# Kernel tuning notes

Hardware: AMD Instinct MI355X
Metric: run time of the kernel (lower is better)

Reference implementation:

```python
import jax
import jax.numpy as jnp
from jax import lax
import numpy as np

D_MODEL = 1024
BATCH = 2
SEQ = 16384
DEPTH = 2

GRID_W = 64
CTX_LEN = 256

FNET_GROUPS = 4
FNET_GROUP_DIM = 128
FNET_WIDTH = FNET_GROUPS * FNET_GROUP_DIM

NA_HEADS = 8
NA_HEAD_DIM = 64
NA_WIDTH = NA_HEADS * NA_HEAD_DIM
NA_KH = 8
NA_KW = 16
NA_SCALE = NA_HEAD_DIM ** -0.5

MLA_HEADS = 8
MLA_Q_LORA = 256
MLA_KV_LORA = 128
MLA_NOPE_DIM = 64
MLA_ROPE_DIM = 32
MLA_V_DIM = 64
MLA_WIDTH = MLA_HEADS * MLA_V_DIM
MLA_SCALE = (MLA_NOPE_DIM + MLA_ROPE_DIM) ** -0.5
ATTN_BLOCK = 128
ROPE_BASE = 10000.0

N_BRANCH = 3
BRANCH_DIM = 512

FFN_HIDDEN = -(-8 * D_MODEL // (3 * 256)) * 256

NORM_EPS = 1e-5
DEEPNORM_ALPHA = (2 * DEPTH) ** 0.25
DEEPNORM_BETA = (8 * DEPTH) ** -0.25

IN_SIZES = (FNET_WIDTH, NA_WIDTH, NA_WIDTH, NA_WIDTH, MLA_Q_LORA, MLA_KV_LORA, MLA_ROPE_DIM, N_BRANCH * D_MODEL)
IN_DIM = int(sum(IN_SIZES))
IN_OFFSETS = [int(v) for v in np.cumsum(IN_SIZES)[:-1]]


def layer_norm(x, g, b):
    xf = x.astype(jnp.float32)
    mu = jnp.mean(xf, axis=-1, keepdims=True)
    var = jnp.mean(jnp.square(xf - mu), axis=-1, keepdims=True)
    y = (xf - mu) * lax.rsqrt(var + NORM_EPS) * g.astype(jnp.float32) + b.astype(jnp.float32)
    return y.astype(x.dtype)


def rms_norm(x, g):
    xf = x.astype(jnp.float32)
    y = xf * lax.rsqrt(jnp.mean(jnp.square(xf), axis=-1, keepdims=True) + NORM_EPS) * g.astype(jnp.float32)
    return y.astype(x.dtype)


def rope_tables(n):
    t = jnp.arange(n, dtype=jnp.int32)
    rows = (t // GRID_W).astype(jnp.float32)
    cols = (t % GRID_W).astype(jnp.float32)
    n_freq = MLA_ROPE_DIM // 4
    inv_freq = ROPE_BASE ** (-jnp.arange(n_freq, dtype=jnp.float32) / n_freq)
    ang = jnp.concatenate([rows[:, None] * inv_freq, cols[:, None] * inv_freq], axis=-1)
    return jnp.cos(ang), jnp.sin(ang)


def axial_rope(x, cos, sin):
    xf = x.astype(jnp.float32)
    half = x.shape[-1] // 2
    x1, x2 = xf[..., :half], xf[..., half:]
    return jnp.concatenate([x1 * cos - x2 * sin, x2 * cos + x1 * sin], axis=-1).astype(x.dtype)


def split_heads(z, n_heads):
    b, n, w = z.shape
    return z.reshape(b, n, n_heads, w // n_heads)


def fourier_mix(z):
    b, n, _ = z.shape
    zg = z.reshape(b, n, FNET_GROUPS, FNET_GROUP_DIM).astype(jnp.float32)
    y = jnp.fft.fft2(zg, axes=(1, 3), norm='ortho').real
    return y.reshape(b, n, FNET_WIDTH).astype(z.dtype)


def softmax_attend(q, k, v, scale):
    s = jnp.einsum('bqhd,bkhd->bhqk', q, k, preferred_element_type=jnp.float32) * scale
    p = jax.nn.softmax(s, axis=-1).astype(v.dtype)
    return jnp.einsum('bhqk,bkhd->bqhd', p, v)


def blocked_attend(q, k, v, scale):
    b, n, h, dq = q.shape
    qb = q.reshape(b, n // ATTN_BLOCK, ATTN_BLOCK, h, dq).transpose(1, 0, 2, 3, 4)
    out = lax.map(lambda qi: softmax_attend(qi, k, v, scale), qb)
    return out.transpose(1, 0, 2, 3, 4).reshape(b, n, h, v.shape[-1])


def neighbourhood_attention(q, k, v, k_ctx, v_ctx, rpb, n_rows):
    b, n, h, dh = q.shape
    kh = min(NA_KH, n_rows)
    kw = NA_KW
    qg = q.reshape(b, n_rows, GRID_W, h, dh).transpose(1, 0, 2, 3, 4)
    kg = k.reshape(b, n_rows, GRID_W, h, dh)
    vg = v.reshape(b, n_rows, GRID_W, h, dh)
    cols = jnp.arange(GRID_W, dtype=jnp.int32)
    col_start = jnp.clip(cols - kw // 2, 0, GRID_W - kw)
    col_idx = col_start[:, None] + jnp.arange(kw, dtype=jnp.int32)
    dc = col_idx - cols[:, None] + (NA_KW - 1)
    rpb_c = rpb.astype(jnp.float32)[:, :, dc]
    n_loc = kh * kw

    def row_fn(args):
        r, q_r = args
        rs = jnp.clip(r - kh // 2, 0, n_rows - kh)
        k_rows = lax.dynamic_slice_in_dim(kg, rs, kh, axis=1)
        v_rows = lax.dynamic_slice_in_dim(vg, rs, kh, axis=1)
        k_win = k_rows[:, :, col_idx]
        v_win = v_rows[:, :, col_idx]
        dr = rs + jnp.arange(kh, dtype=jnp.int32) - r + (NA_KH - 1)
        bias = jnp.take(rpb_c, dr, axis=1).transpose(0, 2, 1, 3)
        s_loc = jnp.einsum('bwhd,bkwjhd->bhwkj', q_r, k_win, preferred_element_type=jnp.float32) * NA_SCALE + bias[None]
        s_ctx = jnp.einsum('bwhd,bchd->bhwc', q_r, k_ctx, preferred_element_type=jnp.float32) * NA_SCALE
        s = jnp.concatenate([s_loc.reshape(b, h, GRID_W, n_loc), s_ctx], axis=-1)
        p = jax.nn.softmax(s, axis=-1).astype(v.dtype)
        p_loc = p[..., :n_loc].reshape(b, h, GRID_W, kh, kw)
        p_ctx = p[..., n_loc:]
        return (jnp.einsum('bhwkj,bkwjhd->bwhd', p_loc, v_win)
                + jnp.einsum('bhwc,bchd->bwhd', p_ctx, v_ctx))

    out = lax.map(row_fn, (jnp.arange(n_rows, dtype=jnp.int32), qg))
    return out.transpose(1, 0, 2, 3, 4).reshape(b, n, h * dh)


def mla_queries(cq, g_q, w_uq, w_qr, rope):
    b, n, _ = cq.shape
    cq = rms_norm(cq, g_q)
    q_nope = (cq @ w_uq).reshape(b, n, MLA_HEADS, MLA_NOPE_DIM)
    q_rope = (cq @ w_qr).reshape(b, n, MLA_HEADS, MLA_ROPE_DIM)
    if rope is not None:
        q_rope = axial_rope(q_rope, rope[0][:, None, :], rope[1][:, None, :])
    return jnp.concatenate([q_nope, q_rope], axis=-1)


def mla_keys_values(ckv, kr, g_kv, w_uk, w_uv, rope):
    b, n, _ = ckv.shape
    ckv = rms_norm(ckv, g_kv)
    k_nope = (ckv @ w_uk).reshape(b, n, MLA_HEADS, MLA_NOPE_DIM)
    v = (ckv @ w_uv).reshape(b, n, MLA_HEADS, MLA_V_DIM)
    if rope is not None:
        kr = axial_rope(kr, rope[0], rope[1])
    k_rope = jnp.broadcast_to(kr[:, :, None, :], (b, n, MLA_HEADS, MLA_ROPE_DIM))
    return jnp.concatenate([k_nope, k_rope], axis=-1), v


def merge_branches(ys, g, w_branch, w_out):
    b, n, _ = g.shape
    y = jnp.stack(ys, axis=2)
    proj = jnp.einsum('bngi,gio->bngo', y, w_branch)
    gate = jax.nn.sigmoid(g.reshape(b, n, N_BRANCH, D_MODEL).astype(jnp.float32)).astype(proj.dtype)
    return jnp.sum(gate * proj, axis=2) @ w_out


def mixer(h, hc, lp, rope, n_rows, need_ctx):
    b, n, _ = h.shape
    f, nq, nk, nv, cq, ckv, kr, g = jnp.split(h @ lp['w_in'], IN_OFFSETS, axis=-1)
    fc, nqc, nkc, nvc, cqc, ckvc, krc, gc = jnp.split(hc @ lp['w_in'], IN_OFFSETS, axis=-1)
    na_kc, na_vc = split_heads(nkc, NA_HEADS), split_heads(nvc, NA_HEADS)
    mla_kc, mla_vc = mla_keys_values(ckvc, krc, lp['g_kv'], lp['w_uk'], lp['w_uv'], None)
    y_f = fourier_mix(f)
    y_na = neighbourhood_attention(split_heads(nq, NA_HEADS), split_heads(nk, NA_HEADS), split_heads(nv, NA_HEADS),
                                   na_kc, na_vc, lp['rpb'], n_rows)
    mla_k, mla_v = mla_keys_values(ckv, kr, lp['g_kv'], lp['w_uk'], lp['w_uv'], rope)
    mla_q = mla_queries(cq, lp['g_q'], lp['w_uq'], lp['w_qr'], rope)
    y_mla = blocked_attend(mla_q, jnp.concatenate([mla_kc, mla_k], axis=1),
                           jnp.concatenate([mla_vc, mla_v], axis=1), MLA_SCALE).reshape(b, n, MLA_WIDTH)
    out = merge_branches([y_f, y_na, y_mla], g, lp['w_branch'], lp['w_out'])
    if not need_ctx:
        return out, None
    n_ctx = hc.shape[1]
    yc_f = fourier_mix(fc)
    yc_na = softmax_attend(split_heads(nqc, NA_HEADS), na_kc, na_vc, NA_SCALE).reshape(b, n_ctx, NA_WIDTH)
    mla_qc = mla_queries(cqc, lp['g_q'], lp['w_uq'], lp['w_qr'], None)
    yc_mla = softmax_attend(mla_qc, mla_kc, mla_vc, MLA_SCALE).reshape(b, n_ctx, MLA_WIDTH)
    out_c = merge_branches([yc_f, yc_na, yc_mla], gc, lp['w_branch'], lp['w_out'])
    return out, out_c


def swiglu(h, w_gate, w_up, w_down):
    return (jax.nn.silu(h @ w_gate) * (h @ w_up)) @ w_down


def setup_inputs(seed: int = 0) -> dict:
    key = jax.random.key(seed)
    ks = jax.random.split(key, 32)

    def nrm(k, shape, scale):
        return jax.random.normal(k, shape, dtype=jnp.float32) * scale

    L, D, F = DEPTH, D_MODEL, FFN_HIDDEN
    return {
        'x': nrm(ks[0], (BATCH, SEQ, D), 1.0),
        'c': nrm(ks[1], (BATCH, D), 1.0),
        'ctx': nrm(ks[2], (BATCH, CTX_LEN, D), 1.0),
        'c_ctx': nrm(ks[3], (D,), 1.0),
        'ln_in_g': 1.0 + nrm(ks[4], (D,), 0.02),
        'ln_in_b': nrm(ks[5], (D,), 0.02),
        'w_mod': nrm(ks[6], (L, D, 6 * D), 0.1 * D ** -0.5),
        'b_mod': nrm(ks[7], (L, 6 * D), 0.02),
        'w_in': nrm(ks[8], (L, D, IN_DIM), D ** -0.5),
        'mla_q_norm_g': 1.0 + nrm(ks[9], (L, MLA_Q_LORA), 0.02),
        'mla_kv_norm_g': 1.0 + nrm(ks[10], (L, MLA_KV_LORA), 0.02),
        'w_uq': nrm(ks[11], (L, MLA_Q_LORA, MLA_HEADS * MLA_NOPE_DIM), MLA_Q_LORA ** -0.5),
        'w_qr': nrm(ks[12], (L, MLA_Q_LORA, MLA_HEADS * MLA_ROPE_DIM), MLA_Q_LORA ** -0.5),
        'w_uk': nrm(ks[13], (L, MLA_KV_LORA, MLA_HEADS * MLA_NOPE_DIM), MLA_KV_LORA ** -0.5),
        'w_uv': nrm(ks[14], (L, MLA_KV_LORA, MLA_HEADS * MLA_V_DIM), MLA_KV_LORA ** -0.5),
        'na_rpb': nrm(ks[15], (L, NA_HEADS, 2 * NA_KH - 1, 2 * NA_KW - 1), 0.1),
        'w_branch': nrm(ks[16], (L, N_BRANCH, BRANCH_DIM, D), BRANCH_DIM ** -0.5),
        'w_out': nrm(ks[17], (L, D, D), DEEPNORM_BETA * D ** -0.5),
        'ln1_g': 1.0 + nrm(ks[18], (L, D), 0.02),
        'ln1_b': nrm(ks[19], (L, D), 0.02),
        'ln2_g': 1.0 + nrm(ks[20], (L, D), 0.02),
        'ln2_b': nrm(ks[21], (L, D), 0.02),
        'w_ffn_gate': nrm(ks[22], (L, D, F), D ** -0.5),
        'w_ffn_up': nrm(ks[23], (L, D, F), D ** -0.5),
        'w_ffn_down': nrm(ks[24], (L, F, D), DEEPNORM_BETA * F ** -0.5),
    }


def reference(x, c, ctx, c_ctx, ln_in_g, ln_in_b, w_mod, b_mod, w_in, mla_q_norm_g, mla_kv_norm_g,
              w_uq, w_qr, w_uk, w_uv, na_rpb, w_branch, w_out, ln1_g, ln1_b, ln2_g, ln2_b,
              w_ffn_gate, w_ffn_up, w_ffn_down):
    n = x.shape[1]
    n_rows = n // GRID_W
    rope = rope_tables(n)
    x_lat = layer_norm(x, ln_in_g, ln_in_b)
    x_ctx = layer_norm(ctx, ln_in_g, ln_in_b)
    silu_c = jax.nn.silu(c)
    silu_cc = jax.nn.silu(c_ctx)
    for l in range(DEPTH):
        last = l == DEPTH - 1
        lp = {'w_in': w_in[l], 'g_q': mla_q_norm_g[l], 'g_kv': mla_kv_norm_g[l], 'w_uq': w_uq[l],
# ... rest of the reference not shown
```

## Files before the change

kernel.hip:

```cpp
#include <hip/hip_runtime.h>
#include <hip/hip_cooperative_groups.h>
#include <stdint.h>
#include <cstdio>
namespace cg = cooperative_groups;

#ifndef COOP
#define COOP 1
#endif

typedef __attribute__((ext_vector_type(8))) short bf16x8;
typedef __attribute__((ext_vector_type(4))) short bf16x4;
typedef __attribute__((ext_vector_type(16))) float f32x16;
typedef unsigned short u16;
typedef __attribute__((ext_vector_type(4))) unsigned int u32x4;

constexpr int D = 1024;
constexpr int NBATCH = 2;
constexpr int SEQ = 16384;
constexpr int CTXL = 256;
constexpr int KPB = SEQ + CTXL;
constexpr int T = NBATCH * KPB;
constexpr int NRT = T / 128;
constexpr int FH = 2816;
constexpr int IN_DIM = 5536;
constexpr float LOG2E = 1.4426950408889634f;
constexpr float NA_SCALE_L2 = 0.125f * LOG2E;
constexpr float MLA_SCALE_L2 = 0.10206207261596575f * LOG2E;
constexpr float ALPHA = 1.4142135623730951f;
constexpr float EPS = 1e-5f;
constexpr float RS128 = 0.08838834764831845f;

constexpr size_t al256(size_t x) { return (x + 255) & ~(size_t)255; }
constexpr size_t O_WF = 0;
constexpr size_t O_WP = O_WF + (size_t)1024 * 1024 * 2;
constexpr size_t O_WG = O_WP + (size_t)2048 * 1024 * 2;
constexpr size_t O_WUQ = O_WG + (size_t)3072 * 1024 * 2;
constexpr size_t O_WUKV = O_WUQ + (size_t)768 * 256 * 2;
constexpr size_t O_WB = O_WUKV + (size_t)1024 * 128 * 2;
constexpr size_t O_WO = O_WB + (size_t)3 * 1024 * 512 * 2;
constexpr size_t O_WGU = O_WO + (size_t)1024 * 1024 * 2;
constexpr size_t O_WD = O_WGU + (size_t)5632 * 1024 * 2;
constexpr size_t O_MA = O_WD + (size_t)1024 * 2816 * 2;
constexpr size_t O_MB = O_MA + (size_t)256 * 256 * 2;
constexpr size_t O_MC = O_MB + (size_t)128 * 256 * 2;
constexpr size_t O_TW = O_MC + (size_t)256 * 512 * 2;
constexpr size_t O_MODP = O_TW + (size_t)128 * 128 * 2 * 4;
constexpr size_t O_MOD = O_MODP + (size_t)16 * 2 * 3 * 6144 * 4;
constexpr size_t O_XCTX = O_MOD + (size_t)2 * 3 * 6144 * 4;
constexpr size_t O_D1C = O_XCTX + (size_t)512 * 1024 * 4;
constexpr size_t O_A = O_D1C + (size_t)2 * 512 * 2 * 256 * 2;
constexpr size_t O_RQ = O_A + (size_t)T * 1024 * 2;
constexpr size_t O_QNA = O_RQ;
constexpr size_t O_KNA = O_QNA + (size_t)T * 512 * 2;
constexpr size_t O_VNAT = O_KNA + (size_t)T * 512 * 2;
constexpr size_t O_RY = O_VNAT + (size_t)T * 512 * 2;
constexpr size_t O_Y = O_RY;
constexpr size_t O_D1 = O_RY;
constexpr size_t O_LAT = O_RY + (size_t)67108864;
constexpr size_t O_D2 = O_RY + (size_t)T * 1536 * 2;
constexpr size_t O_QM = O_D2 + (size_t)67108864;
constexpr size_t O_KN = O_QM + (size_t)T * 768 * 2;
constexpr size_t O_KRR = O_KN + (size_t)T * 512 * 2;
constexpr size_t O_VMT = O_KRR + (size_t)T * 32 * 2;
constexpr size_t O_END = O_VMT + (size_t)T * 512 * 2;
constexpr size_t O_BAR = (O_END + 255) & ~(size_t)255;
constexpr size_t O_WSEND = O_BAR + 3456 * 4;
constexpr size_t O_FB = O_QM;
constexpr size_t O_M = O_RQ;
constexpr size_t O_HH = O_RQ;

struct Params {
  const float *x, *c, *ctx, *c_ctx, *ln_in_g, *ln_in_b, *w_mod, *b_mod, *w_in, *gq, *gkv, *w_uq, *w_qr, *w_uk,
      *w_uv, *rpb, *w_branch, *w_out, *ln1_g, *ln1_b, *ln2_g, *ln2_b, *w_gate, *w_up, *w_down;
  float* out;
  unsigned char* ws;
};

__device__ __forceinline__ u16 f2bf(float f) {
  uint32_t u = __float_as_uint(f);
  u += 0x7fffu + ((u >> 16) & 1u);
  return (u16)(u >> 16);
}
typedef __attribute__((ext_vector_type(2))) __bf16 bf16v2;
typedef __attribute__((ext_vector_type(2))) float f32v2;
__device__ __forceinline__ uint32_t pack2(float a, float b) {
  const f32v2 v = {a, b};
  return __builtin_bit_cast(uint32_t, __builtin_convertvector(v, bf16v2));
}
__device__ __forceinline__ uint4 pair_swap(uint2 a, uint2 b) {
  const auto rx = __builtin_amdgcn_permlane32_swap(a.x, b.x, false, false);
  const auto ry = __builtin_amdgcn_permlane32_swap(a.y, b.y, false, false);
  return make_uint4(rx[0], ry[0], rx[1], ry[1]);
}
__device__ __forceinline__ float bf2f(u16 v) { return __uint_as_float(((uint32_t)v) << 16); }
__device__ __forceinline__ float wsum(float v) {
#pragma unroll
  for (int o = 32; o > 0; o >>= 1) v += __shfl_xor(v, o);
  return v;
}
__device__ __forceinline__ float fsigmoid(float v) { return 1.f / (1.f + __expf(-v)); }

__device__ __forceinline__ int ltid() {
  int t = threadIdx.x;
  asm volatile("" : "+v"(t));
  return t;
}

template <typename Tp>
__device__ __forceinline__ Tp* wsp(const Params& p, size_t off) { return (Tp*)(p.ws + off); }

__device__ __forceinline__ float* xrow(const Params& p, int row) {
  int b = row / KPB, kk = row - b * KPB;
  if (kk < CTXL) return wsp<float>(p, O_XCTX) + (size_t)(b * CTXL + kk) * D;
  return p.out + (size_t)(b * SEQ + kk - CTXL) * D;
}

constexpr int LSTR = 72;
constexpr int SM_A = 128 * LSTR;

template <bool DEEP = true>
__device__ __forceinline__ void gemm_core(f32x16 (&acc)[2][2], const u16* __restrict__ A, size_t lda,
                                          const u16* __restrict__ B, size_t ldb, int K, u16* smem) {
  const int tid = ltid(), lane = tid & 63, wave = tid >> 6;
  const int wm = wave >> 1, wn = wave & 1, r = lane & 31, hh = lane >> 5;
  u16* sA = smem;
  u16* sB = smem + 2 * SM_A;
  const int lrow = tid >> 3, lkc = (tid & 7) * 8;
  const unsigned char* gab = (const unsigned char*)A;
  const unsigned char* gbb = (const unsigned char*)B;
  uint32_t oa[4], ob[4];
#pragma unroll
  for (int i = 0; i < 4; i++) {
    oa[i] = (uint32_t)(((size_t)(lrow + 32 * i) * lda + lkc) * 2);
    ob[i] = (uint32_t)(((size_t)(lrow + 32 * i) * ldb + lkc) * 2);
  }
  u16* wa = sA + lrow * LSTR + lkc;
  u16* wb = sB + lrow * LSTR + lkc;
  const u16* pa = sA + (wm * 64 + r) * LSTR + hh * 8;
  const u16* pb = sB + (wn * 64 + r) * LSTR + hh * 8;
  u32x4 a0r[4], b0r[4], a1r[4], b1r[4];
#define G_LOAD(ar, br, ko)                                               \
  _Pragma("unroll") for (int i = 0; i < 4; i++) {                        \
    ar[i] = *(const u32x4*)(gab + (size_t)(ko)*2 + oa[i]);               \
    br[i] = *(const u32x4*)(gbb + (size_t)(ko)*2 + ob[i]);               \
  }
#define G_STORE(ar, br, buf)                                             \
  _Pragma("unroll") for (int i = 0; i < 4; i++) {                        \
    *(u32x4*)(wa + (buf)*SM_A + 32 * i * LSTR) = ar[i];                  \
    *(u32x4*)(wb + (buf)*SM_A + 32 * i * LSTR) = br[i];                  \
// ... 114 lines not shown
__device__ __forceinline__ size_t job_od(int k) {
  switch (k) { case 0: return O_WP; case 1: return O_WG; case 2: return O_WUQ; case 3: return O_WUKV; case 4: return O_WB;
    case 5: return O_WO; case 6: return O_WGU; default: return O_WD; }
}
__device__ void prep_weights(const Params& p, int l, int bid, int nb, u16* smem) {
  float* tile = (float*)smem;
  const int tid = ltid();
  int start = 0;
#pragma unroll 1
  for (int kind = 0; kind < 8; kind++) {
    const int Kk = job_kd(kind);
    const int nkt = Kk >> 6, ntile = (job_nd(kind) >> 6) * nkt;
    u16* dst = wsp<u16>(p, job_od(kind));
    const float* ksc = kind == 2 ? p.gq + l * 256 : (kind == 3 ? p.gkv + l * 128 : nullptr);
    for (int t = (bid + nb - (start % nb)) % nb; t < ntile; t += nb) {
      const int nt = t / nkt, kt = t - nt * nkt;
      const int n0 = nt * 64, k0 = kt * 64;
      {
        const int kq = tid >> 4, nn4 = (tid & 15) * 4;
        int ld;
        const float* sp = src_col(p, l, kind, n0 + nn4, ld);
#pragma unroll
        for (int i = 0; i < 4; i++) {
          const int kk = i * 16 + kq;
          float4 v = make_float4(0.f, 0.f, 0.f, 0.f);
          if (sp) v = *(const float4*)(sp + (size_t)(k0 + kk) * ld);
          if (ksc) {
            const float sc = ksc[k0 + kk];
            v.x *= sc; v.y *= sc; v.z *= sc; v.w *= sc;
          }
          float* tp = tile + kk * 65 + nn4;
          tp[0] = v.x; tp[1] = v.y; tp[2] = v.z; tp[3] = v.w;
        }
      }
      __syncthreads();
#pragma unroll
      for (int i = 0; i < 2; i++) {
        const int c = tid + 256 * i;
        const int nn = c >> 3, kc = (c & 7) * 8;
        const float* tp = tile + kc * 65 + nn;
        uint4 o;
        o.x = pack2(tp[0], tp[65]);
        o.y = pack2(tp[2 * 65], tp[3 * 65]);
        o.z = pack2(tp[4 * 65], tp[5 * 65]);
        o.w = pack2(tp[6 * 65], tp[7 * 65]);
        *(uint4*)(dst + (size_t)(n0 + nn) * Kk + k0 + kc) = o;
      }
      __syncthreads();
    }
    start += ntile;
  }
  {
    float* ctab = (float*)smem;
    __syncthreads();
    if (tid < 128) ctab[tid] = cospif((float)tid * (1.f / 64.f));
    __syncthreads();
    u16* dst = wsp<u16>(p, O_WF);
    for (int it = bid; it < 512; it += nb) {
      const int o = it * 256 + tid;
      const int np = o & 1023, k8 = (o >> 10) * 8;
      const int reim = np >> 9, g = (np >> 7) & 3, m = np & 127;
      const float* w = p.w_in + (size_t)l * D * IN_DIM + (size_t)k8 * IN_DIM + g * 128;
      const int sh = reim ? 96 : 0;
      float a8[8];
#pragma unroll
      for (int j = 0; j < 8; j++) a8[j] = 0.f;
#pragma unroll 4
      for (int c = 0; c < 128; c++) {
        const float tw = ctab[(m * c + sh) & 127];
#pragma unroll
        for (int j = 0; j < 8; j++) a8[j] += w[(size_t)j * IN_DIM + c] * tw;
      }
      uint4 ov;
      ov.x = pack2(a8[0] * RS128, a8[1] * RS128);
      ov.y = pack2(a8[2] * RS128, a8[3] * RS128);
      ov.z = pack2(a8[4] * RS128, a8[5] * RS128);
      ov.w = pack2(a8[6] * RS128, a8[7] * RS128);
      *(uint4*)(dst + (size_t)np * 1024 + k8) = ov;
    }
    __syncthreads();
  }
}

__device__ void prep_tables(const Params& p, int bid, int nb) {
  u16* MA = wsp<u16>(p, O_MA);
  u16* MB = wsp<u16>(p, O_MB);
  u16* MC = wsp<u16>(p, O_MC);
  float* TW = wsp<float>(p, O_TW);
  const int total = 65536 + 32768 + 131072 + 16384;
  for (int idx = bid * 256 + ltid(); idx < total; idx += nb * 256) {
    if (idx < 65536) {
      const int n = idx >> 8, k = idx & 255;
      const int nt = n >> 7, wn = (n >> 6) & 1, jb = (n >> 5) & 1, klo = nt * 64 + wn * 32 + (n & 31);
      const int ri = k >> 7, nhi = k & 127;
      const int xx = (klo * nhi) & 127;
      const float c = cospif((float)xx * (1.f / 64.f)), s = sinpif((float)xx * (1.f / 64.f));
      float v = jb == 0 ? (ri == 0 ? c : -s) : (ri == 0 ? -s : -c);
      MA[idx] = f2bf(v * RS128);
    } else if (idx < 65536 + 32768) {
      const int i2 = idx - 65536;
      const int khi = i2 >> 8, k = i2 & 255;
      const int ri = k >> 7, nlo = k & 127;
      const int xx = (khi * nlo) & 127;
      const float c = cospif((float)xx * (1.f / 64.f)), s = sinpif((float)xx * (1.f / 64.f));
      MB[i2] = f2bf((ri == 0 ? c : s) * RS128);
    } else if (idx < 65536 + 32768 + 131072) {
      const int i2 = idx - 65536 - 32768;
      const int kk = i2 >> 9, k = i2 & 511;
      const int ri = k >> 8, nn = k & 255;
      const int xx = (kk * nn) & 255;
      const float c = cospif((float)xx * (1.f / 128.f)), s = sinpif((float)xx * (1.f / 128.f));
      MC[i2] = f2bf((ri == 0 ? c : -s) * 0.0625f);
    } else {
      const int i2 = idx - 65536 - 32768 - 131072;
      const int klo = i2 >> 7, nlo = i2 & 127;
      const int xx = klo * nlo;
      TW[i2 * 2] = cospif((float)xx * (1.f / 8192.f));
      TW[i2 * 2 + 1] = sinpif((float)xx * (1.f / 8192.f));
    }
  }
}

__device__ void prep_modp(const Params& p, int bid, int nb) {
  float* modp = wsp<float>(p, O_MODP);
  for (int it = bid; it < 2 * 16 * 24; it += nb) {
    const int l = it / (16 * 24), rem = it - l * 16 * 24, kc = rem / 24, nblk = rem - kc * 24;
    const int n = nblk * 256 + ltid();
    const float* w = p.w_mod + (size_t)l * D * 6144 + n;
    float a0 = 0.f, a1 = 0.f, a2 = 0.f;
#pragma unroll 8
    for (int kk = 0; kk < 64; kk++) {
      const int k = kc * 64 + kk;
      const float wv = w[(size_t)k * 6144];
      float c0 = p.c[k], c1 = p.c[1024 + k], c2 = p.c_ctx[k];
      c0 = c0 / (1.f + __expf(-c0));
      c1 = c1 / (1.f + __expf(-c1));
      c2 = c2 / (1.f + __expf(-c2));
      a0 += c0 * wv;
      a1 += c1 * wv;
      a2 += c2 * wv;
    }
    float* o = modp + ((size_t)(kc * 2 + l) * 3) * 6144 + n;
    o[0] = a0;
    o[6144] = a1;
    o[2 * 6144] = a2;
  }
}
__device__ void prep_modr(const Params& p, int bid, int nb) {
  const float* modp = wsp<float>(p, O_MODP);
  float* mod = wsp<float>(p, O_MOD);
  for (int idx = bid * 256 + ltid(); idx < 2 * 3 * 6144; idx += nb * 256) {
    const int l = idx / (3 * 6144), n = idx % 6144;
    float v = p.b_mod[l * 6144 + n];
    for (int kc = 0; kc < 16; kc++) v += modp[(size_t)kc * 2 * 3 * 6144 + idx];
    mod[idx] = v;
  }
}

__device__ void ln_phase(const Params& p, int mode, const float* g, const float* bta, int lmod, int shoff, int scoff,
                         bool skip_ctx, int bid, int nb, int lres = 0, int goff = -1) {
  const int lane = ltid() & 63, wave = ltid() >> 6;
  u16* A = wsp<u16>(p, O_A);
  const float* mod = wsp<float>(p, O_MOD);
  float4 gg[4], bb[4], sh[4], sc[4], gt[4];
#pragma unroll
  for (int q = 0; q < 4; q++) gt[q] = make_float4(0.f, 0.f, 0.f, 0.f);
  int cur_mg = -1;
#pragma unroll
  for (int q = 0; q < 4; q++) {
    const int c0 = (q >> 1) * 512 + lane * 8 + (q & 1) * 4;
    gg[q] = *(const float4*)(g + c0);
    bb[q] = *(const float4*)(bta + c0);
// ... 137 lines not shown
#pragma unroll
          for (int j = 0; j < 2; j++)
#pragma unroll
            for (int gp = 0; gp < 2; gp++) {
              const int kk = kk0 + wm_ * 64 + i * 32 + 8 * (2 * gp + hh_);
              const int col = cb + wn_ * 64 + j * 32 + r_;
              uint2 oa, ob;
              oa.x = pack2(acc[i][j][8 * gp], acc[i][j][8 * gp + 1]);
              oa.y = pack2(acc[i][j][8 * gp + 2], acc[i][j][8 * gp + 3]);
              ob.x = pack2(acc[i][j][8 * gp + 4], acc[i][j][8 * gp + 5]);
              ob.y = pack2(acc[i][j][8 * gp + 6], acc[i][j][8 * gp + 7]);
              *(uint4*)(dst + ((size_t)(b * 512 + col)) * KPB + kk) = make_uint4(oa.x, oa.y, ob.x, ob.y);
            }
      }
    }
  PATCH_LOOP_END
  PATCH_LOOP_BEGIN(256, 8, 8, 8)
    f32x16 acc[2][2];
    zero_acc(acc);
    {
      const int rt = prt, ct = pct;
      const int b = rt >> 7, nlo = rt & 127;
      gemm_core(acc, A + (size_t)(b * KPB + CTXL + nlo) * D, (size_t)128 * D,
                wsp<u16>(p, O_WF) + (size_t)ct * 128 * D, D, D, smem);
      u16* dst = wsp<u16>(p, O_D1);
#pragma unroll
      for (int i = 0; i < 2; i++)
#pragma unroll
        for (int j = 0; j < 2; j++)
#pragma unroll
          for (int gp = 0; gp < 2; gp++) {
            const int nhi = wm_ * 64 + i * 32 + 8 * (2 * gp + hh_);
            const int n = ct * 128 + wn_ * 64 + j * 32 + r_;
            const int reim = n >> 9, jj = n & 511;
            uint2 oa, ob;
            oa.x = pack2(acc[i][j][8 * gp], acc[i][j][8 * gp + 1]);
            oa.y = pack2(acc[i][j][8 * gp + 2], acc[i][j][8 * gp + 3]);
            ob.x = pack2(acc[i][j][8 * gp + 4], acc[i][j][8 * gp + 5]);
            ob.y = pack2(acc[i][j][8 * gp + 6], acc[i][j][8 * gp + 7]);
            *(uint4*)(dst + ((((size_t)(b * 512 + jj)) * 128 + nlo) * 2 + reim) * 128 + nhi) = pair_swap(oa, ob);
          }
    }
  PATCH_LOOP_END
  if (!last) {
    for (int t2 = bid; t2 < 32; t2 += nb) {
      f32x16 acc[2][2];
      zero_acc(acc);
      const int rt = t2 >> 3, ct = t2 & 7;
      const int b = rt >> 1, rb = rt & 1;
      gemm_core(acc, A + (size_t)(b * KPB + rb * 128) * D, D, wsp<u16>(p, O_WF) + (size_t)ct * 128 * D, D, D, smem);
      u16* dst = wsp<u16>(p, O_D1C);
#pragma unroll
      for (int i = 0; i < 2; i++)
#pragma unroll
        for (int j = 0; j < 2; j++)
#pragma unroll
          for (int gp = 0; gp < 2; gp++) {
            const int nc = rb * 128 + wm_ * 64 + i * 32 + 8 * (2 * gp + hh_);
            const int n = ct * 128 + wn_ * 64 + j * 32 + r_;
            const int reim = n >> 9, jj = n & 511;
            uint2 oa, ob;
            oa.x = pack2(acc[i][j][8 * gp], acc[i][j][8 * gp + 1]);
            oa.y = pack2(acc[i][j][8 * gp + 2], acc[i][j][8 * gp + 3]);
            ob.x = pack2(acc[i][j][8 * gp + 4], acc[i][j][8 * gp + 5]);
            ob.y = pack2(acc[i][j][8 * gp + 6], acc[i][j][8 * gp + 7]);
            *(uint4*)(dst + (((size_t)(b * 512 + jj)) * 2 + reim) * 256 + nc) = pair_swap(oa, ob);
          }
    }
  }
}

__device__ __forceinline__ float inv_freq(int i) {
  switch (i) {
    case 0: return 1.0f;
    case 1: return 0.31622776601683794f;
    case 2: return 0.1f;
    case 3: return 0.03162277660168379f;
    case 4: return 0.01f;
    case 5: return 0.0031622776601683794f;
    case 6: return 0.001f;
    default: return 0.00031622776601683794f;
  }
}
__device__ __forceinline__ void rope_cs(int kk, int e, float& cs, float& sn) {
  if (kk < CTXL) { cs = 1.f; sn = 0.f; return; }
  const int tkn = kk - CTXL;
  const float pos = (e < 8) ? (float)(tkn >> 6) : (float)(tkn & 63);
  const float ang = pos * inv_freq(e & 7);
  double xr = (double)ang * 0.31830988618379067;
  xr -= 2.0 * floor(xr * 0.5);
  const float yr = (float)xr;
  cs = cospif(yr);
  sn = sinpif(yr);
}

__device__ __forceinline__ void row_rms(const u16* A, size_t lda, int K, float* rs) {
  const int tid = ltid();
  const int row = tid >> 1, half = tid & 1;
  const u16* pr = A + (size_t)row * lda + half * (K >> 1);
  float s = 0.f;
  for (int c = 0; c < (K >> 1); c += 8) {
    uint4 v = *(const uint4*)(pr + c);
    const uint32_t w[4] = {v.x, v.y, v.z, v.w};
#pragma unroll
    for (int q = 0; q < 4; q++) {
      const float a = __uint_as_float(w[q] << 16), bq = __uint_as_float(w[q] & 0xffff0000u);
      s += a * a + bq * bq;
    }
  }
  s += __shfl_xor(s, 1);
  if (half == 0) rs[row] = rsqrtf(s / (float)K + EPS);
  __syncthreads();
}

__device__ void phase_p2(const Params& p, int l, int bid, int nb, u16* smem) {
  EPI_DECL
  const u16* LAT = wsp<u16>(p, O_LAT);
  float* rs = (float*)(smem + 4 * SM_A);
  const int nQ = NRT * 6, nKV = NRT * 8, nFA = 1024 * 2, nKR = NRT;
  const int total = nQ + nKV + nFA + nKR;
  for (int t = bid; t < total; t += nb) {
    if (t < nQ) {
      const int rt = t / 6, ct = t - rt * 6;
      const int row0 = rt * 128, b = row0 / KPB, kk0 = row0 - b * KPB;
      row_rms(LAT + (size_t)row0 * 512, 512, 256, rs);
      f32x16 acc[2][2];
      zero_acc(acc);
      gemm_core(acc, wsp<u16>(p, O_WUQ) + (size_t)ct * 128 * 256, 256, LAT + (size_t)row0 * 512, 512, 256, smem);
      u16* QM = wsp<u16>(p, O_QM);
      if (ct < 4) {
#pragma unroll
        for (int i = 0; i < 2; i++)
#pragma unroll
          for (int j = 0; j < 2; j++)
#pragma unroll
            for (int gp = 0; gp < 2; gp++) {
              const int rl = wn_ * 64 + j * 32 + r_;
              const int col = ct * 128 + wm_ * 64 + i * 32 + 8 * (2 * gp + hh_);
              const int h = col >> 6, d = col & 63;
              const float sc = rs[rl] * MLA_SCALE_L2;
              uint2 oa, ob;
              oa.x = pack2(acc[i][j][8 * gp] * sc, acc[i][j][8 * gp + 1] * sc);
              oa.y = pack2(acc[i][j][8 * gp + 2] * sc, acc[i][j][8 * gp + 3] * sc);
              ob.x = pack2(acc[i][j][8 * gp + 4] * sc, acc[i][j][8 * gp + 5] * sc);
              ob.y = pack2(acc[i][j][8 * gp + 6] * sc, acc[i][j][8 * gp + 7] * sc);
              *(uint4*)(QM + (size_t)(row0 + rl) * 768 + h * 96 + d) = pair_swap(oa, ob);
            }
      } else {
        const int wt = (ct - 4) * 2 + wm_;
#pragma unroll
        for (int j = 0; j < 2; j++) {
          const int rl = wn_ * 64 + j * 32 + r_;
          const float sc = rs[rl] * MLA_SCALE_L2;
          uint2 p1[4], p2[4];
#pragma unroll
          for (int g = 0; g < 4; g++) {
            const int idx = wt * 32 + 8 * g + 4 * hh_;
            const int e16 = idx & 15;
            float o1[4], o2[4];
#pragma unroll
            for (int q = 0; q < 4; q++) {
              float cs, sn;
              rope_cs(kk0 + rl, e16 + q, cs, sn);
              const float x1 = acc[0][j][4 * g + q] * sc, x2 = acc[1][j][4 * g + q] * sc;
              o1[q] = x1 * cs - x2 * sn;
              o2[q] = x2 * cs + x1 * sn;
            }
            p1[g].x = pack2(o1[0], o1[1]);
            p1[g].y = pack2(o1[2], o1[3]);
            p2[g].x = pack2(o2[0], o2[1]);
            p2[g].y = pack2(o2[2], o2[3]);
          }
#pragma unroll
          for (int gp = 0; gp < 2; gp++) {
            u16* qd = QM + (size_t)(row0 + rl) * 768 + (2 * wt + gp) * 96 + 64 + 8 * hh_;
            *(uint4*)qd = pair_swap(p1[2 * gp], p1[2 * gp + 1]);
            *(uint4*)(qd + 16) = pair_swap(p2[2 * gp], p2[2 * gp + 1]);
          }
        }
      }
      __syncthreads();
    } else if (t < nQ + nKV) {
      const int t2 = t - nQ;
      const int rt = t2 >> 3, ct = t2 & 7;
      const int row0 = rt * 128, b = row0 / KPB, kk0 = row0 - b * KPB;
      row_rms(LAT + (size_t)row0 * 512 + 256, 512, 128, rs);
      f32x16 acc[2][2];
      zero_acc(acc);
      if (ct < 4) {
        gemm_core(acc, wsp<u16>(p, O_WUKV) + (size_t)ct * 128 * 128, 128, LAT + (size_t)row0 * 512 + 256, 512, 128,
                  smem);
        u16* KN = wsp<u16>(p, O_KN);
#pragma unroll
        for (int i = 0; i < 2; i++)
#pragma unroll
          for (int j = 0; j < 2; j++)
#pragma unroll
            for (int gp = 0; gp < 2; gp++) {
              const int rl = wn_ * 64 + j * 32 + r_;
              const int col = ct * 128 + wm_ * 64 + i * 32 + 8 * (2 * gp + hh_);
              const float sc = rs[rl];
              uint2 oa, ob;
              oa.x = pack2(acc[i][j][8 * gp] * sc, acc[i][j][8 * gp + 1] * sc);
              oa.y = pack2(acc[i][j][8 * gp + 2] * sc, acc[i][j][8 * gp + 3] * sc);
              ob.x = pack2(acc[i][j][8 * gp + 4] * sc, acc[i][j][8 * gp + 5] * sc);
              ob.y = pack2(acc[i][j][8 * gp + 6] * sc, acc[i][j][8 * gp + 7] * sc);
              *(uint4*)(KN + (size_t)(row0 + rl) * 512 + col) = pair_swap(oa, ob);
            }
      } else {
        gemm_core(acc, LAT + (size_t)row0 * 512 + 256, 512, wsp<u16>(p, O_WUKV) + (size_t)ct * 128 * 128, 128, 128,
                  smem);
        u16* VMT = wsp<u16>(p, O_VMT);
#pragma unroll
        for (int i = 0; i < 2; i++)
#pragma unroll
          for (int j = 0; j < 2; j++)
#pragma unroll
            for (int gp = 0; gp < 2; gp++) {
              const int ra = wm_ * 64 + i * 32 + 16 * gp + 4 * hh_;
              const int rb2 = ra + 8;
              const int rst = wm_ * 64 + i * 32 + 8 * (2 * gp + hh_);
              const int col = (ct - 4) * 128 + wn_ * 64 + j * 32 + r_;
              uint2 oa, ob;
              oa.x = pack2(acc[i][j][8 * gp] * rs[ra], acc[i][j][8 * gp + 1] * rs[ra + 1]);
              oa.y = pack2(acc[i][j][8 * gp + 2] * rs[ra + 2], acc[i][j][8 * gp + 3] * rs[ra + 3]);
              ob.x = pack2(acc[i][j][8 * gp + 4] * rs[rb2], acc[i][j][8 * gp + 5] * rs[rb2 + 1]);
              ob.y = pack2(acc[i][j][8 * gp + 6] * rs[rb2 + 2], acc[i][j][8 * gp + 7] * rs[rb2 + 3]);
              *(uint4*)(VMT + ((size_t)(b * 512 + col)) * KPB + kk0 + rst) = make_uint4(oa.x, oa.y, ob.x, ob.y);
            }
      }
      __syncthreads();
    } else if (t < nQ + nKV + nFA) {
      const int t2 = t - nQ - nKV;
      const int rt = t2 >> 1, ct = t2 & 1;
      const int b = rt >> 9, jj = rt & 511;
      f32x16 acc[2][2];
      zero_acc(acc);
      gemm_core(acc, wsp<u16>(p, O_D1) + (size_t)rt * 128 * 256, 256, wsp<u16>(p, O_MA) + (size_t)ct * 128 * 256, 256,
                256, smem);
      const float* TW = wsp<float>(p, O_TW);
      u16* D2 = wsp<u16>(p, O_D2);
      const int klo = ct * 64 + wn_ * 32 + r_;
      const float2* twp = (const float2*)TW + klo;
#pragma unroll
      for (int i = 0; i < 2; i++)
      {
        uint2 pr[4], pi[4];
#pragma unroll
        for (int g = 0; g < 4; g++) {
          const int nlo = wm_ * 64 + i * 32 + 8 * g + 4 * hh_;
          float re[4], im[4];
#pragma unroll
          for (int q = 0; q < 4; q++) {
            const float2 tw = twp[(nlo + q) * 128];
            const float ar = acc[i][0][4 * g + q], ai = acc[i][1][4 * g + q];
            re[q] = ar * tw.x + ai * tw.y;
            im[q] = ai * tw.x - ar * tw.y;
          }
          pr[g].x = pack2(re[0], re[1]);
          pr[g].y = pack2(re[2], re[3]);
          pi[g].x = pack2(im[0], im[1]);
          pi[g].y = pack2(im[2], im[3]);
        }
#pragma unroll
        for (int gp = 0; gp < 2; gp++) {
          u16* d = D2 + ((((size_t)(b * 128 + klo)) * 512 + jj) * 2) * 128 + wm_ * 64 + i * 32 + 8 * (2 * gp + hh_);
          *(uint4*)d = pair_swap(pr[2 * gp], pr[2 * gp + 1]);
          *(uint4*)(d + 128) = pair_swap(pi[2 * gp], pi[2 * gp + 1]);
        }
      }
    } else {
      const int rt = t - nQ - nKV - nFA;
      u16* KRR = wsp<u16>(p, O_KRR);
      for (int idx = ltid(); idx < 128 * 16; idx += 256) {
        const int rl = idx >> 4, e16 = idx & 15;
        const int row = rt * 128 + rl, b = row / KPB, kk = row - b * KPB;
        const float x1 = bf2f(LAT[(size_t)row * 512 + 384 + e16]), x2 = bf2f(LAT[(size_t)row * 512 + 400 + e16]);
        float cs, sn;
        rope_cs(kk, e16, cs, sn);
        KRR[(size_t)row * 32 + e16] = f2bf(x1 * cs - x2 * sn);
        KRR[(size_t)row * 32 + 16 + e16] = f2bf(x2 * cs + x1 * sn);
      }
    }
  }
}

template <int MODE>
__device__ void attn_item(const Params& p, int l, int b, int h, int q0  ,
                          int ntiles  , int rs0, int ycol, u16* smem) {
  constexpr int DQK = MODE == 0 ? 96 : 64;
  constexpr int KSTR = DQK + 8;
  constexpr int NKS = DQK / 16;
  constexpr int CPR = DQK / 8;
  constexpr int NKC = 64 * CPR / 256;
  const int tid = ltid(), lane = tid & 63, wave = tid >> 6, r = lane & 31, hh = lane >> 5;
  u16* Ks = smem;
  u16* Vs = smem + 2 * 64 * KSTR;
  const unsigned char* wsb = p.ws;
  const int qk = q0 + wave * 32 + r;
  const size_t qrow = (size_t)b * KPB + qk;
  bf16x8 qf[NKS];
  {
    const u16* qp = MODE == 0 ? wsp<u16>(p, O_QM) + qrow * 768 + h * 96 : wsp<u16>(p, O_QNA) + qrow * 512 + h * 64;
#pragma unroll
    for (int ks = 0; ks < NKS; ks++) qf[ks] = *(const bf16x8*)(qp + ks * 16 + hh * 8);
  }
  const short one_or_zero = hh == 0 ? (short)0x3F80 : (short)0;
  const bf16x8 kone = {one_or_zero, 0, 0, 0, 0, 0, 0, 0};
  bf16x8 qm = {0, 0, 0, 0, 0, 0, 0, 0};
  int qr = 0, qc = 0, rsq = 0, cs = 0;
  const float* rpb = nullptr;
  if (MODE == 1 && rs0 >= 0) {
    const int tkn = qk - CTXL;
    qr = tkn >> 6;
    qc = tkn & 63;
    rsq = min(max(qr - 4, 0), 248);
    cs = min(max(qc - 8, 0), 48);
    rpb = p.rpb + ((size_t)(l * 8 + h)) * 15 * 31;
  }
  f32x16 o[2];
#pragma unroll
  for (int e = 0; e < 16; e++) { o[0][e] = 0.f; o[1][e] = 0.f; }
  float lsum = 0.f;
  float m = 0.f;
  const bf16x8 ones = {(short)0x3F80, (short)0x3F80, (short)0x3F80, (short)0x3F80,
                       (short)0x3F80, (short)0x3F80, (short)0x3F80, (short)0x3F80};

#define KGEO(i)                                                                                          \
  uint32_t kof##i, kmu##i;                                                                               \
  int kls##i;                                                                                            \
  {                                                                                                      \
    const int c = tid + 256 * (i);                                                                       \
    const int row = c / CPR, cc = c - row * CPR;                                                         \
    if (MODE == 0 && cc >= 8) {                                                                          \
      kof##i = (uint32_t)(O_KRR + ((size_t)(b * KPB + row) * 32 + (cc - 8) * 8) * 2);                    \
      kmu##i = 64u;                                                                                      \
    } else {                                                                                             \
      kof##i = (uint32_t)((MODE == 0 ? O_KN : O_KNA) + ((size_t)(b * KPB + row) * 512 + h * 64 + cc * 8) * 2); \
      kmu##i = 1024u;                                                                                    \
    }                                                                                                    \
    kls##i = row * KSTR + cc * 8;                                                                        \
  }
#define VGEO(i)                                                                                          \
  uint32_t vof##i;                                                                                       \
  int vls##i;                                                                                            \
  bool vsx##i;                                                                                           \
  {                                                                                                      \
    const int c = tid + 256 * (i);                                                                       \
    const int d = c >> 3, cc = c & 7;                                                                    \
    vof##i = (uint32_t)((MODE == 0 ? O_VMT : O_VNAT) + ((size_t)(b * 512 + h * 64 + d) * KPB + cc * 8) * 2); \
    vls##i = d * 72 + cc * 8;                                                                            \
    vsx##i = (d & 8) != 0;                                                                               \
  }
  KGEO(0) KGEO(1) KGEO(2) VGEO(0) VGEO(1)
  (void)kof2; (void)kmu2; (void)kls2;
  u32x4 kr0A, kr1A, kr2A, vr0A, vr1A, kr0B, kr1B, kr2B, vr0B, vr1B;
  kr2A = kr1A = kr0A = vr0A = vr1A = kr2B = kr1B = kr0B = vr0B = vr1B = (u32x4){0u, 0u, 0u, 0u};
#define TILE_KK0(t) ((MODE == 1 && (t) >= 4) ? (uint32_t)(CTXL + 64 * min(rs0 + (t)-4, 255)) : (uint32_t)(64 * (t)))
#define LOAD_KV(t, S)                                                                   \
  {                                                                                     \
    const uint32_t kk0_ = TILE_KK0(t);                                                  \
    kr0##S = *(const u32x4*)(wsb + (size_t)(kof0 + kk0_ * kmu0));                       \
// ... 269 lines not shown
#pragma unroll 1
    for (int g = 0; g < 3; g++) {
      uint32_t gp[2][2][8];
      {
        f32x16 acc[2][2];
        zero_acc(acc);
        gemm_core<true>(acc, wsp<u16>(p, O_WG) + (size_t)(g * 1024 + ct * 128) * D, D, A + (size_t)rt * 128 * D, D, D,
                        smem);
#pragma unroll
        for (int i = 0; i < 2; i++)
#pragma unroll
          for (int j = 0; j < 2; j++)
#pragma unroll
            for (int e = 0; e < 8; e++)
              gp[i][j][e] = pack2(fsigmoid(acc[i][j][2 * e]), fsigmoid(acc[i][j][2 * e + 1]));
      }
      {
        f32x16 acc[2][2];
        zero_acc(acc);
        gemm_core<false>(acc, wsp<u16>(p, O_WB) + (size_t)(g * 1024 + ct * 128) * 512, 512,
                         Y + (size_t)rt * 128 * 1536 + g * 512, 1536, 512, smem);
#pragma unroll
        for (int i = 0; i < 2; i++)
#pragma unroll
          for (int j = 0; j < 2; j++)
#pragma unroll
            for (int e = 0; e < 8; e++) {
              mg[i][j][2 * e] += __uint_as_float(gp[i][j][e] << 16) * acc[i][j][2 * e];
              mg[i][j][2 * e + 1] += __uint_as_float(gp[i][j][e] & 0xffff0000u) * acc[i][j][2 * e + 1];
            }
      }
    }
#pragma unroll
    for (int i = 0; i < 2; i++)
#pragma unroll
      for (int j = 0; j < 2; j++)
#pragma unroll
        for (int gp = 0; gp < 2; gp++) {
          const int row = rt * 128 + wn_ * 64 + j * 32 + r_;
          const int col = ct * 128 + wm_ * 64 + i * 32 + 8 * (2 * gp + hh_);
          uint2 oa, ob;
          oa.x = pack2(mg[i][j][8 * gp], mg[i][j][8 * gp + 1]);
          oa.y = pack2(mg[i][j][8 * gp + 2], mg[i][j][8 * gp + 3]);
          ob.x = pack2(mg[i][j][8 * gp + 4], mg[i][j][8 * gp + 5]);
          ob.y = pack2(mg[i][j][8 * gp + 6], mg[i][j][8 * gp + 7]);
          *(uint4*)(M + (size_t)row * D + col) = pair_swap(oa, ob);
        }
  PATCH_LOOP_END
}

__device__ void phase_resid(const Params& p, int l, bool last, const u16* Ain, size_t lda, const u16* W, int K,
                            int bid, int nb, u16* smem) {
  EPI_DECL
  const int nrt_ = n_row_tiles(last);
  PATCH_LOOP_BEGIN(nrt_, 8, 8, 8)
    const int rt = row_tile(last, prt), ct = pct;
    f32x16 acc[2][2];
    zero_acc(acc);
    gemm_core(acc, W + (size_t)ct * 128 * K, K, Ain + (size_t)rt * 128 * lda, lda, K, smem);
    u16* FB = wsp<u16>(p, O_FB);
#pragma unroll
    for (int i = 0; i < 2; i++)
#pragma unroll
      for (int j = 0; j < 2; j++)
#pragma unroll
        for (int gp = 0; gp < 2; gp++) {
          const int row = rt * 128 + wn_ * 64 + j * 32 + r_;
          const int col = ct * 128 + wm_ * 64 + i * 32 + 8 * (2 * gp + hh_);
          uint2 oa, ob;
          oa.x = pack2(acc[i][j][8 * gp], acc[i][j][8 * gp + 1]);
          oa.y = pack2(acc[i][j][8 * gp + 2], acc[i][j][8 * gp + 3]);
          ob.x = pack2(acc[i][j][8 * gp + 4], acc[i][j][8 * gp + 5]);
          ob.y = pack2(acc[i][j][8 * gp + 6], acc[i][j][8 * gp + 7]);
          *(uint4*)(FB + (size_t)row * D + col) = pair_swap(oa, ob);
        }
  PATCH_LOOP_END
}

__device__ void phase_p7(const Params& p, int l, bool last, int bid, int nb, u16* smem) {
  EPI_DECL
  const u16* A = wsp<u16>(p, O_A);
  u16* HH = wsp<u16>(p, O_HH);
  const int nrt_ = n_row_tiles(last);
  PATCH_LOOP_BEGIN(nrt_, 44, 16, 4)
    const int rt = row_tile(last, prt), ct = pct;
    f32x16 acc[2][2];
    zero_acc(acc);
    gemm_core(acc, wsp<u16>(p, O_WGU) + (size_t)ct * 128 * D, D, A + (size_t)rt * 128 * D, D, D, smem);
#pragma unroll
    for (int j = 0; j < 2; j++)
#pragma unroll
      for (int gp = 0; gp < 2; gp++) {
        const int row = rt * 128 + wn_ * 64 + j * 32 + r_;
        const int q = (ct * 2 + wm_) * 32 + 8 * (2 * gp + hh_);
        float hv[8];
#pragma unroll
        for (int t = 0; t < 8; t++) {
          const float gt = acc[0][j][8 * gp + t], up = acc[1][j][8 * gp + t];
          hv[t] = gt * fsigmoid(gt) * up;
        }
        uint2 oa, ob;
        oa.x = pack2(hv[0], hv[1]);
        oa.y = pack2(hv[2], hv[3]);
        ob.x = pack2(hv[4], hv[5]);
        ob.y = pack2(hv[6], hv[7]);
        *(uint4*)(HH + (size_t)row * FH + q) = pair_swap(oa, ob);
      }
  PATCH_LOOP_END
}

constexpr int NPHASE = 3 + 9 * 2;

__device__ void run_phase(const Params& p, int ph, int bid, int nb, u16* smem) {
  if (ph == 0) {
    prep_tables(p, bid, nb);
    prep_modp(p, bid, nb);
    prep_weights(p, 0, bid, nb, smem);
    return;
  }
  if (ph == 1) { prep_modr(p, bid, nb); return; }
  if (ph == 2) { ln_phase(p, 0, p.ln_in_g, p.ln_in_b, 0, 0, 1024, false, bid, nb); return; }
  const int l = (ph - 3) / 9, s = (ph - 3) % 9;
  const bool last = (l == 1);
  switch (s) {
    case 0: phase_p1(p, l, last, bid, nb, smem); break;
    case 1: phase_p2(p, l, bid, nb, smem); break;
    case 2: phase_p3(p, l, last, bid, nb, smem); break;
    case 3: phase_p4(p, l, last, bid, nb, smem); break;
    case 4: phase_resid(p, l, last, wsp<u16>(p, O_M), D, wsp<u16>(p, O_WO), D, bid, nb, smem); break;
    case 5: ln_phase(p, 1, p.ln1_g + l * D, p.ln1_b + l * D, l, 3072, 4096, last, bid, nb, l, 2048); break;
    case 6: phase_p7(p, l, last, bid, nb, smem); break;
    case 7: phase_resid(p, l, last, wsp<u16>(p, O_HH), FH, wsp<u16>(p, O_WD), FH, bid, nb, smem); break;
    default:
      ln_phase(p, 1, p.ln2_g + l * D, p.ln2_b + l * D, last ? -1 : l + 1, 0, 1024, last, bid, nb, l, 5120);
      if (!last) prep_weights(p, l + 1, bid, nb, smem);
      break;
  }
}


#define XB_TMO      128
#define XB_XCNT(j)  (256  + 64 * (j))
#define XB_XSUB(j)  (1280 + 64 * (j))
#define XB_XGEN(j)  (2304 + 64 * (j))
#define XB_TOP      3328
#define XB_TOPGEN   3392
#define XCD_BAR_WORDS 3456
#define XB_SPIN_CAP (1u << 20)
#define LAS __attribute__((address_space(3)))
__device__ __forceinline__ unsigned xb_ld(unsigned* p) { return __hip_atomic_load(p, __ATOMIC_RELAXED, __HIP_MEMORY_SCOPE_AGENT); }
__device__ __forceinline__ unsigned xb_add(unsigned* p, unsigned v) { return __hip_atomic_fetch_add(p, v, __ATOMIC_RELAXED, __HIP_MEMORY_SCOPE_AGENT); }
__device__ __forceinline__ unsigned xb_xcc_id() { return (unsigned)__builtin_amdgcn_s_getreg((3 << 11) | 20) & 0xFu; }
#define XB_SPIN(cond, bar) do { unsigned _sp = 0; while (cond) { __builtin_amdgcn_s_sleep(1); \
    if ((++_sp & 255u) == 0u) { if (xb_ld(&(bar)[XB_TMO])) break; if (_sp > XB_SPIN_CAP) { atomicAdd(&(bar)[XB_TMO], 1u); break; } } } } while (0)
struct XcdBarrier {
  unsigned* bar; unsigned x;
  volatile LAS unsigned* st;
};
__device__ __forceinline__ XcdBarrier xcd_barrier_post(unsigned* bar, volatile LAS unsigned* st) {
  XcdBarrier b; b.bar = bar; b.x = xb_xcc_id(); b.st = st;
  if (threadIdx.x == 0) (void)xb_add(&bar[XB_XCNT(b.x)], 1u);
  return b;
}
__device__ __forceinline__ void xcd_barrier_complete(unsigned* bar, unsigned x, unsigned& nloc, unsigned& nx) {
  const unsigned G = gridDim.x * gridDim.y * gridDim.z;
  unsigned sum, cnt, mine, sp = 0u;
  for (;;) {
    sum = 0u; cnt = 0u; mine = 0u;
#pragma unroll
    for (unsigned j = 0; j < 16; ++j) { const unsigned c = xb_ld(&bar[XB_XCNT(j)]); sum += c; cnt += (c > 0u) ? 1u : 0u; mine = (j == x) ? c : mine; }
    if (sum == G) break;
    __builtin_amdgcn_s_sleep(1);
    if ((++sp & 255u) == 0u) { if (xb_ld(&bar[XB_TMO])) break; if (sp > XB_SPIN_CAP) { atomicAdd(&bar[XB_TMO], 1u); break; } }
  }
  nloc = mine > 0u ? mine : 1u; nx = cnt > 0u ? cnt : 1u;
}
__device__ __forceinline__ void xcd_barrier(const XcdBarrier& b) {
  asm volatile("s_waitcnt vmcnt(0)" ::: "memory");
  __syncthreads();
  if (threadIdx.x == 0) {
    unsigned* bar = b.bar;
    __builtin_amdgcn_s_waitcnt(0);
    unsigned nloc = b.st[0], nx = b.st[1];
    if (nloc == 0u) { xcd_barrier_complete(bar, b.x, nloc, nx); b.st[0] = nloc; b.st[1] = nx; }
    const unsigned old = xb_add(&bar[XB_XSUB(b.x)], 1u);
    const unsigned gen = old / nloc;
    if (old + 1u == (gen + 1u) * nloc) {
      __builtin_amdgcn_fence(__ATOMIC_RELEASE, "agent");
      asm volatile("s_waitcnt vmcnt(0)" ::: "memory");
      const unsigned og = xb_add(&bar[XB_TOP], 1u);
      const unsigned tg = og / nx;
// ... 74 lines not shown
```

Baseline: 8.145 ms.

## Precompute rotary cos/sin table and use linear tile order in SwiGLU gate/up phase

Adds a small 256x8 table of cos/sin values, filled once in the prep phase, and replaces the per-element double-precision angle reduction and cospif/sinpif calls in the MLA q-rope and k-rope paths with table lookups. Separately, the fused gate/up GEMM phase drops the patched/swizzled tile loop macro and iterates tiles in plain row-major order across blocks. The table removes expensive FP64 and transcendental work from epilogues. The loop change alters tile scheduling and L2 reuse, which may help or hurt.

```diff
diff --git a/kernel.hip b/kernel.hip
--- a/kernel.hip
+++ b/kernel.hip
@@ -64,7 +64,8 @@
 constexpr size_t O_VMT = O_KRR + (size_t)T * 32 * 2;
 constexpr size_t O_END = O_VMT + (size_t)T * 512 * 2;
 constexpr size_t O_BAR = (O_END + 255) & ~(size_t)255;
-constexpr size_t O_WSEND = O_BAR + 3456 * 4;
+constexpr size_t O_ROPE = (O_BAR + 3456 * 4 + 255) & ~(size_t)255;
+constexpr size_t O_WSEND = O_ROPE + 256 * 8 * 2 * 4;
 constexpr size_t O_FB = O_QM;
 constexpr size_t O_M = O_RQ;
 constexpr size_t O_HH = O_RQ;
@@ -345,12 +346,18 @@
   }
 }
 
+__device__ __forceinline__ void rope_entry(int posi, int f, float& cs, float& sn);
 __device__ void prep_tables(const Params& p, int bid, int nb) {
   u16* MA = wsp<u16>(p, O_MA);
   u16* MB = wsp<u16>(p, O_MB);
   u16* MC = wsp<u16>(p, O_MC);
   float* TW = wsp<float>(p, O_TW);
   const int total = 65536 + 32768 + 131072 + 16384;
+  for (int idx = bid * 256 + ltid(); idx < 2048; idx += nb * 256) {
+    float cs, sn;
+    rope_entry(idx >> 3, idx & 7, cs, sn);
+    wsp<float2>(p, O_ROPE)[idx] = make_float2(cs, sn);
+  }
   for (int idx = bid * 256 + ltid(); idx < total; idx += nb * 256) {
     if (idx < 65536) {
       const int n = idx >> 8, k = idx & 255;
@@ -654,16 +661,21 @@
     default: return 0.00031622776601683794f;
   }
 }
-__device__ __forceinline__ void rope_cs(int kk, int e, float& cs, float& sn) {
-  if (kk < CTXL) { cs = 1.f; sn = 0.f; return; }
-  const int tkn = kk - CTXL;
-  const float pos = (e < 8) ? (float)(tkn >> 6) : (float)(tkn & 63);
-  const float ang = pos * inv_freq(e & 7);
+__device__ __forceinline__ void rope_entry(int posi, int f, float& cs, float& sn) {
+  const float ang = (float)posi * inv_freq(f);
   double xr = (double)ang * 0.31830988618379067;
   xr -= 2.0 * floor(xr * 0.5);
   const float yr = (float)xr;
   cs = cospif(yr);
   sn = sinpif(yr);
+}
+__device__ __forceinline__ void rope_cs(const float2* __restrict__ rtab, int kk, int e, float& cs, float& sn) {
+  if (kk < CTXL) { cs = 1.f; sn = 0.f; return; }
+  const int tkn = kk - CTXL;
+  const int posi = (e < 8) ? (tkn >> 6) : (tkn & 63);
+  const float2 v = rtab[posi * 8 + (e & 7)];
+  cs = v.x;
+  sn = v.y;
 }
 
 __device__ __forceinline__ void row_rms(const u16* A, size_t lda, int K, float* rs) {
@@ -733,7 +745,7 @@
 #pragma unroll
             for (int q = 0; q < 4; q++) {
               float cs, sn;
-              rope_cs(kk0 + rl, e16 + q, cs, sn);
+              rope_cs(wsp<float2>(p, O_ROPE), kk0 + rl, e16 + q, cs, sn);
               const float x1 = acc[0][j][4 * g + q] * sc, x2 = acc[1][j][4 * g + q] * sc;
               o1[q] = x1 * cs - x2 * sn;
               o2[q] = x2 * cs + x1 * sn;
@@ -849,7 +861,7 @@
         const int row = rt * 128 + rl, b = row / KPB, kk = row - b * KPB;
         const float x1 = bf2f(LAT[(size_t)row * 512 + 384 + e16]), x2 = bf2f(LAT[(size_t)row * 512 + 400 + e16]);
         float cs, sn;
-        rope_cs(kk, e16, cs, sn);
+        rope_cs(wsp<float2>(p, O_ROPE), kk, e16, cs, sn);
         KRR[(size_t)row * 32 + e16] = f2bf(x1 * cs - x2 * sn);
         KRR[(size_t)row * 32 + 16 + e16] = f2bf(x2 * cs + x1 * sn);
       }
@@ -1285,8 +1297,9 @@
   const u16* A = wsp<u16>(p, O_A);
   u16* HH = wsp<u16>(p, O_HH);
   const int nrt_ = n_row_tiles(last);
-  PATCH_LOOP_BEGIN(nrt_, 44, 16, 4)
-    const int rt = row_tile(last, prt), ct = pct;
+  for (int t = bid; t < nrt_ * 44; t += nb) {
+    const int prt = t / 44, ct = t - prt * 44;
+    const int rt = row_tile(last, prt);
     f32x16 acc[2][2];
     zero_acc(acc);
     gemm_core(acc, wsp<u16>(p, O_WGU) + (size_t)ct * 128 * D, D, A + (size_t)rt * 128 * D, D, D, smem);
@@ -1309,7 +1322,7 @@
         ob.y = pack2(hv[6], hv[7]);
         *(uint4*)(HH + (size_t)row * FH + q) = pair_swap(oa, ob);
       }
-  PATCH_LOOP_END
+  }
 }
 
 constexpr int NPHASE = 3 + 9 * 2;
```

Result: no change. 8.142 ms (-0.0%).
